# Kernel tuning notes

Hardware: AMD Instinct MI355X
Metric: run time of the kernel (lower is better)

## Reference

```python
"""One inference step (DEPTH layers) of a hybrid streaming encoder trunk.

Each layer: x <- x + W_out( sig(g_A) * SB(h) + sig(g_B) * RWKV7(h) ),  h = RMSNorm(x).
Both mixers read the same normalised input through ONE combined input projection whose
columns are partitioned into [A: q,k,v,z_A | merge gates g_A,g_B | B: r,k,v,w-lora,a-lora,z_B].
Mixer A = stick-breaking attention (16 heads x 64, strictly causal, no softmax, no positions).
Mixer B = RWKV-7 time mixing (16 heads x 64, data-dependent decay, vector-valued delta update),
          with a width-2 token shift on its projected columns.
Each branch is multiplied by a SiLU gate path (z_A / z_B), projected to D_MODEL, merged by
per-channel sigmoid gates, then one output projection. Final RMSNorm after the stack.

Inputs:
  x_prompt   (BATCH, SEQ, D_MODEL)        first SEQ frames of BATCH new streams
  x_sample   (DEC_BATCH, DEC_SEQ, D_MODEL) next frames of DEC_BATCH running streams
  cache_sb_k (DEPTH, DEC_BATCH, H_A, PAST_LEN, D_HEAD_A)  stick-breaking keys of past frames
  cache_sb_v (DEPTH, DEC_BATCH, H_A, PAST_LEN, D_HEAD_A)  stick-breaking values of past frames
  state_shift(DEPTH, DEC_BATCH, 1, C_SHIFT)  last projected RWKV row (token-shift buffer)
  state_wkv  (DEPTH, DEC_BATCH, H_B, D_HEAD_B, D_HEAD_B)  RWKV-7 matrix state (value x key)
  + weights (leading DEPTH axis) and final_norm_g (D_MODEL,)

Output tuple:
  (y_prompt (BATCH,SEQ,D_MODEL), y_sample (DEC_BATCH,DEC_SEQ,D_MODEL),
   k_prompt (DEPTH,BATCH,H_A,SEQ,D_HEAD_A), v_prompt (same),
   shift_prompt (DEPTH,BATCH,1,C_SHIFT), wkv_prompt (DEPTH,BATCH,H_B,D_HEAD_B,D_HEAD_B),
   k_sample (DEPTH,DEC_BATCH,H_A,DEC_SEQ,D_HEAD_A), v_sample (same),
   shift_sample (DEPTH,DEC_BATCH,1,C_SHIFT), wkv_sample (DEPTH,DEC_BATCH,H_B,D_HEAD_B,D_HEAD_B))
"""
import jax, jax.numpy as jnp
from jax import lax

D_MODEL = 1024
BATCH = 4
SEQ = 4096
DEPTH = 1
DEC_BATCH = 32
DEC_SEQ = 16
PAST_LEN = 1024

CHUNK = 64
Q_BLOCK = 2 * CHUNK
H_A = 16
D_HEAD_A = 64
D_A = H_A * D_HEAD_A
H_B = 16
D_HEAD_B = 64
D_B = H_B * D_HEAD_B
W_LORA = 64
A_LORA = 64
C_A = 4 * D_A
C_GATE = 2 * D_MODEL
C_SHIFT = 3 * D_B + W_LORA + A_LORA + D_B
N_IN = C_A + C_GATE + C_SHIFT
B_SPLITS = (D_B, 2 * D_B, 3 * D_B, 3 * D_B + W_LORA, 3 * D_B + W_LORA + A_LORA)
EPS = 1e-6
LNX_EPS = 64e-5


def _rmsnorm(x, g):
    xf = x.astype(jnp.float32)
    y = xf * lax.rsqrt(jnp.mean(xf * xf, axis=-1, keepdims=True) + EPS)
    return (y * g.astype(jnp.float32)).astype(x.dtype)


def _sb_attend(q, k, v, q_pos, k_pos):
    """Stick-breaking attention. q (B,H,Tq,Dh); k, v (B,H,Tk,Dh); q_pos (Tq,), k_pos (Tk,).
    A[t,s] = beta[t,s] * prod_{s<j<t} (1 - beta[t,j]), beta = sigmoid(q.k/sqrt(d)), s < t only."""
    z = jnp.einsum('bhqd,bhkd->bhqk', q.astype(jnp.float32), k.astype(jnp.float32)) * (D_HEAD_A ** -0.5)
    valid = k_pos[None, :] < q_pos[:, None]
    log_keep = jnp.where(valid, jax.nn.log_sigmoid(-z), 0.0)
    later = lax.cumsum(log_keep, axis=3, reverse=True) - log_keep
    weight = jnp.where(valid, jnp.exp(jax.nn.log_sigmoid(z) + later), 0.0)
    o = jnp.einsum('bhqk,bhkd->bhqd', weight, v.astype(jnp.float32))
    return o.astype(q.dtype)


def _sb_prompt(q, k, v):
    """Sweep 128-query blocks; block i reads only keys 0..end-1."""
    T = q.shape[2]
    outs = []
    for i in range(T // Q_BLOCK):
        start, end = i * Q_BLOCK, (i + 1) * Q_BLOCK
        outs.append(_sb_attend(q[:, :, start:end], k[:, :, :end], v[:, :, :end],
                               jnp.arange(start, end), jnp.arange(end)))
    return jnp.concatenate(outs, axis=2)


def _wkv_scan(r, w, k, v, kk, a, S0):
    """RWKV-7 per-token recurrence. inputs (B,T,H,N) float32, S0 (B,H,N,N) [value, key].
    S_t = S_{t-1} (diag(w_t) - kk_t^T (kk_t*a_t)) + v_t^T k_t ;  o_t = S_t r_t."""
    def step(S, inp):
        r_t, w_t, k_t, v_t, kk_t, a_t = inp
        sa = jnp.einsum('bhvk,bhk->bhv', S, -kk_t)
        S = (S * w_t[:, :, None, :] + sa[..., None] * (kk_t * a_t)[:, :, None, :]
             + v_t[..., None] * k_t[:, :, None, :])
        return S, jnp.einsum('bhvk,bhk->bhv', S, r_t)
    xs = (r.swapaxes(0, 1), w.swapaxes(0, 1), k.swapaxes(0, 1), v.swapaxes(0, 1),
          kk.swapaxes(0, 1), a.swapaxes(0, 1))
    S, o = lax.scan(step, S0, xs)
    return S, o.swapaxes(0, 1)


def _layer(x, shift_prev, k_past, v_past, wkv_prev, norm_g, w_in, mu_shift, w0, w2, a0, a2,
           k_k, k_a, r_k, lnx_g, lnx_b, w_o_a, w_o_b, w_out):
    B, T, _ = x.shape
    f32 = jnp.float32
    h = _rmsnorm(x, norm_g)
    proj = jnp.einsum('btd,dc->btc', h, w_in)
    p_a = proj[..., :C_A]
    p_gate = proj[..., C_A:C_A + C_GATE]
    p_b = proj[..., C_A + C_GATE:]

    q, k, v, z_a = jnp.split(p_a, 4, axis=-1)
    q = q.reshape(B, T, H_A, D_HEAD_A).transpose(0, 2, 1, 3)
    k = k.reshape(B, T, H_A, D_HEAD_A).transpose(0, 2, 1, 3)
    v = v.reshape(B, T, H_A, D_HEAD_A).transpose(0, 2, 1, 3)
    if k_past is None:
        o_a = _sb_prompt(q, k, v)
    else:
        past = k_past.shape[2]
        k_all = jnp.concatenate([k_past.astype(k.dtype), k], axis=2)
        v_all = jnp.concatenate([v_past.astype(v.dtype), v], axis=2)
        o_a = _sb_attend(q, k_all, v_all, past + jnp.arange(T), jnp.arange(past + T))
    o_a = o_a.transpose(0, 2, 1, 3).reshape(B, T, D_A)
    y_a = jnp.einsum('btc,cd->btd', o_a * jax.nn.silu(z_a), w_o_a)

    p_prev = jnp.concatenate([shift_prev.astype(p_b.dtype), p_b[:, :-1]], axis=1)
    p_mix = p_b + mu_shift * (p_prev - p_b)
    shift_new = p_b[:, -1:]
    r, kb, vb, lat_w, lat_a, z_b = jnp.split(p_mix, B_SPLITS, axis=-1)
    w_raw = -jax.nn.softplus(-(w0 + jnp.einsum('btr,rc->btc', jnp.tanh(lat_w), w2))) - 0.5
    decay = jnp.exp(-jnp.exp(w_raw.astype(f32)))
    a = jax.nn.sigmoid(a0 + jnp.einsum('btr,rc->btc', lat_a, a2))
    kk = (kb * k_k).reshape(B, T, H_B, D_HEAD_B).astype(f32)
    kk = kk / jnp.maximum(jnp.sqrt(jnp.sum(kk * kk, axis=-1, keepdims=True)), 1e-12)
    kb = kb * (1.0 + (a - 1.0) * k_a)
    r_h = r.reshape(B, T, H_B, D_HEAD_B).astype(f32)
    k_h = kb.reshape(B, T, H_B, D_HEAD_B).astype(f32)
    v_h = vb.reshape(B, T, H_B, D_HEAD_B).astype(f32)
    a_h = a.reshape(B, T, H_B, D_HEAD_B).astype(f32)
    w_h = decay.reshape(B, T, H_B, D_HEAD_B)
    wkv_new, o_b = _wkv_scan(r_h, w_h, k_h, v_h, kk, a_h, wkv_prev.astype(f32))
    mean = jnp.mean(o_b, axis=-1, keepdims=True)
    var = jnp.mean(jnp.square(o_b - mean), axis=-1, keepdims=True)
    o_b = ((o_b - mean) * lax.rsqrt(var + LNX_EPS)).reshape(B, T, D_B)
    o_b = o_b * lnx_g.astype(f32) + lnx_b.astype(f32)
    bonus = jnp.sum(r_h * k_h * r_k.astype(f32), axis=-1, keepdims=True) * v_h
    o_b = (o_b + bonus.reshape(B, T, D_B)).astype(x.dtype)
    y_b = jnp.einsum('btc,cd->btd', o_b * jax.nn.silu(z_b), w_o_b)

    g_a, g_b = jnp.split(jax.nn.sigmoid(p_gate), 2, axis=-1)
    y = jnp.einsum('btd,de->bte', g_a * y_a + g_b * y_b, w_out)
    return x + y, k, v, shift_new, wkv_new


def setup_inputs(seed: int = 0) -> dict:
    key = jax.random.key(seed)
    ks = jax.random.split(key, 24)
    nrm = lambda k, shape, s: jax.random.normal(k, shape, jnp.float32) * s
    L = DEPTH
    return {
        "x_prompt": nrm(ks[0], (BATCH, SEQ, D_MODEL), 1.0),
        "x_sample": nrm(ks[1], (DEC_BATCH, DEC_SEQ, D_MODEL), 1.0),
        "cache_sb_k": nrm(ks[2], (L, DEC_BATCH, H_A, PAST_LEN, D_HEAD_A), 1.0),
        "cache_sb_v": nrm(ks[3], (L, DEC_BATCH, H_A, PAST_LEN, D_HEAD_A), 1.0),
        "state_shift": nrm(ks[4], (L, DEC_BATCH, 1, C_SHIFT), 1.0),
        "state_wkv": nrm(ks[5], (L, DEC_BATCH, H_B, D_HEAD_B, D_HEAD_B), 0.5),
        "norm_g": 1.0 + nrm(ks[6], (L, D_MODEL), 0.02),
        "w_in": nrm(ks[7], (L, D_MODEL, N_IN), D_MODEL ** -0.5),
        "mu_shift": jax.random.uniform(ks[8], (L, C_SHIFT), jnp.float32),
        "w0": jax.random.uniform(ks[9], (L, D_B), jnp.float32, -4.0, 0.0),
        "w2": nrm(ks[10], (L, W_LORA, D_B), 0.1 * W_LORA ** -0.5),
        "a0": nrm(ks[11], (L, D_B), 0.1),
        "a2": nrm(ks[12], (L, A_LORA, D_B), 0.1 * A_LORA ** -0.5),
        "k_k": 0.85 + nrm(ks[13], (L, D_B), 0.02),
        "k_a": 1.0 + nrm(ks[14], (L, D_B), 0.02),
        "r_k": nrm(ks[15], (L, H_B, D_HEAD_B), 0.1),
        "lnx_g": 1.0 + nrm(ks[16], (L, D_B), 0.02),
        "lnx_b": nrm(ks[17], (L, D_B), 0.02),
        "w_o_a": nrm(ks[18], (L, D_A, D_MODEL), D_A ** -0.5),
        "w_o_b": nrm(ks[19], (L, D_B, D_MODEL), D_B ** -0.5),
        "w_out": nrm(ks[20], (L, D_MODEL, D_MODEL), D_MODEL ** -0.5),
        "final_norm_g": 1.0 + nrm(ks[21], (D_MODEL,), 0.02),
    }


def reference(x_prompt, x_sample, cache_sb_k, cache_sb_v, state_shift, state_wkv,
              norm_g, w_in, mu_shift, w0, w2, a0, a2, k_k, k_a, r_k, lnx_g, lnx_b,
              w_o_a, w_o_b, w_out, final_norm_g):
    xp, xs = x_prompt, x_sample
    B = xp.shape[0]
    kp_l, vp_l, sp_l, wp_l = [], [], [], []
    ks_l, vs_l, ss_l, ws_l = [], [], [], []
    for l in range(DEPTH):
        params = (norm_g[l], w_in[l], mu_shift[l], w0[l], w2[l], a0[l], a2[l], k_k[l], k_a[l],
                  r_k[l], lnx_g[l], lnx_b[l], w_o_a[l], w_o_b[l], w_out[l])
        zero_shift = jnp.zeros((B, 1, C_SHIFT), xp.dtype)
        zero_wkv = jnp.zeros((B, H_B, D_HEAD_B, D_HEAD_B), jnp.float32)
        xp, kp, vp, sp, wp = _layer(xp, zero_shift, None, None, zero_wkv, *params)
        xs, kss, vss, sss, wss = _layer(xs, state_shift[l], cache_sb_k[l], cache_sb_v[l],
                                        state_wkv[l], *params)
        kp_l.append(kp); vp_l.append(vp); sp_l.append(sp); wp_l.append(wp)
        ks_l.append(kss); vs_l.append(vss); ss_l.append(sss); ws_l.append(wss)
    y_prompt = _rmsnorm(xp, final_norm_g)
    y_sample = _rmsnorm(xs, final_norm_g)
    return (y_prompt, y_sample,
            jnp.stack(kp_l), jnp.stack(vp_l), jnp.stack(sp_l), jnp.stack(wp_l),
            jnp.stack(ks_l), jnp.stack(vs_l), jnp.stack(ss_l), jnp.stack(ws_l))
```

## Files before the change

### kernel.hip

```cpp
#include <hip/hip_runtime.h>
#include <hip/hip_cooperative_groups.h>
#include <cstdio>
#include <cstdint>
namespace cg = cooperative_groups;
__device__ __forceinline__ int lane_id_() { return (int)__builtin_amdgcn_mbcnt_hi(~0u, __builtin_amdgcn_mbcnt_lo(~0u, 0u)); }
#define TIDX (__builtin_amdgcn_readfirstlane((int)(threadIdx.x >> 6)) * 64 + lane_id_())

namespace pg8 {
#define PG8_LAS __attribute__((address_space(3)))
typedef unsigned short bf16_t;
typedef short bf16x8 __attribute__((ext_vector_type(8)));
typedef float f32x4 __attribute__((ext_vector_type(4)));
typedef unsigned u32x4 __attribute__((ext_vector_type(4)));
constexpr int BM = 256, BK = 64, HALF = 128, HTB = HALF * BK * 2  , STAGE_BYTES = 8 * HTB, NXCD = 8, WGM = 8;

__host__ __device__ __forceinline__ int lds_byte(int r, int c) { const int st = (r >> 4) * 2 + (c >> 5), rr = r & 15, cc = c & 31, ob = rr * 64 + cc * 2; return st * 1024 + (ob ^ (((ob >> 9) & 1) << 5)); }
__host__ __device__ __forceinline__ void stage_rc(int b, int& R, int& C) { const int st = b / 1024, sb = b % 1024, swz = sb ^ (((sb >> 9) & 1) << 5); R = (st >> 1) * 16 + swz / 64; C = (st & 1) * 32 + (swz % 64) / 2; }
__host__ __device__ __forceinline__ int perm32(int rho) { const int n = rho >> 4, i = rho & 15; return 8 * (i >> 2) + 4 * n + (i & 3); }

struct Unit { int pm, pn; };
struct Gemm { const bf16_t* A; const bf16_t* Bt; int M, N, K; };

struct StaticOrder {
    int nM, nN, nwg, G, c;
// ... 55 lines not shown
        PG8_WAIT_V(2); PG8_BAR;
        PG8_STAGE(PG8_SB(1, 0), cB + kstep, voffB); PG8_STAGE(PG8_SA(1, 0), cA + kstep, voffA); PG8_STAGE(PG8_SB(1, 1), cB + hstep + kstep, voffB);
        PG8_WAIT_V(6); PG8_BAR;
    } else {
        PG8_STAGE(PG8_SB(0, 0), cB, voffB); PG8_STAGE(PG8_SA(0, 0), cA, voffA); PG8_STAGE(PG8_SB(0, 1), cB + hstep, voffB); PG8_STAGE(PG8_SA(0, 1), cA + hstep, voffA);
        if (wr == 1) PG8_BAR;
        PG8_WAIT_V(4); PG8_BAR;
        PG8_STAGE(PG8_SB(1, 0), cB + kstep, voffB); PG8_STAGE(PG8_SA(1, 0), cA + kstep, voffA); PG8_STAGE(PG8_SB(1, 1), cB + hstep + kstep, voffB);
        PG8_WAIT_V(6); PG8_BAR;
    }
    for (;;) {
        const bool has_next = S.next(ui + 1, nxt);
        const char* nA = has_next ? (const char*)g.A + (size_t)nxt.pm * tstep : cA; const char* nB = has_next ? (const char*)g.Bt + (size_t)nxt.pn * tstep : cB;
        for (int t = 0; t < nt; t += 2) {
            const bool last = (t == nt - 2);
            const char* a1 = cA + (size_t)(t + 1) * kstep;
            const char* a2 = last ? nA : cA + (size_t)(t + 2) * kstep; const char* b2 = last ? nB : cB + (size_t)(t + 2) * kstep;
            const char* a3 = a2 + kstep; const char* b3 = b2 + kstep;
            if (last && has_next) S.a_ready(nxt);
            if constexpr (SP2) {
            PG8_LDB(B0, 0, 0); PG8_LDB(B1, 0, 1); PG8_SCHED; PG8_LDA(At, 0, 0); PG8_STAGE(PG8_SA(1, 1), a1 + hstep, voffA);
            PG8_WAIT_V(8); PG8_WAIT_L(0); PG8_BAR; PG8_MMA(0, 0, At, B0); PG8_MMA(0, 1, At, B1); PG8_BAR; PG8_SCHED;
            PG8_LDA(At, 0, 1); PG8_STAGE(PG8_SB(0, 0), b2, voffB); PG8_STAGE(PG8_SB(0, 1), b2 + hstep, voffB); PG8_STAGE(PG8_SA(0, 0), a2, voffA);
            PG8_WAIT_V(8); PG8_WAIT_L(0); PG8_BAR; PG8_MMA(1, 0, At, B0); PG8_MMA(1, 1, At, B1); PG8_BAR; PG8_SCHED;
            PG8_LDB(B0, 1, 0); PG8_LDB(B1, 1, 1); PG8_SCHED; PG8_LDA(At, 1, 0); PG8_STAGE(PG8_SA(0, 1), a2 + hstep, voffA);
            PG8_WAIT_V(8); PG8_WAIT_L(0); PG8_BAR; PG8_MMA(0, 0, At, B0); PG8_MMA(0, 1, At, B1); PG8_BAR; PG8_SCHED;
            PG8_LDA(At, 1, 1); PG8_STAGE(PG8_SB(1, 0), b3, voffB); PG8_STAGE(PG8_SB(1, 1), b3 + hstep, voffB); PG8_STAGE(PG8_SA(1, 0), a3, voffA);
            PG8_WAIT_V(8); PG8_WAIT_L(0); PG8_BAR; PG8_MMA(1, 0, At, B0); PG8_MMA(1, 1, At, B1); PG8_BAR; PG8_SCHED;
            } else {
            PG8_LDB(B0, 0, 0); PG8_SCHED; PG8_LDA(At, 0, 0); PG8_STAGE(PG8_SA(1, 1), a1 + hstep, voffA);
            PG8_WAIT_L(8); PG8_BAR; PG8_WAIT_L(0); PG8_MMA(0, 0, At, B0); PG8_BAR; PG8_SCHED;
            PG8_LDB(B1, 0, 1); PG8_STAGE(PG8_SB(0, 0), b2, voffB);
            PG8_BAR; PG8_WAIT_L(0); PG8_MMA(0, 1, At, B1); PG8_BAR;
            PG8_LDA(At, 0, 1); PG8_STAGE(PG8_SA(0, 0), a2, voffA);
            PG8_BAR; PG8_WAIT_L(0); PG8_MMA(1, 0, At, B0); PG8_BAR; PG8_SCHED;
            PG8_STAGE(PG8_SB(0, 1), b2 + hstep, voffB);
            PG8_WAIT_V(6); PG8_BAR; PG8_MMA(1, 1, At, B1); PG8_BAR;
            PG8_LDB(B0, 1, 0); PG8_SCHED; PG8_LDA(At, 1, 0); PG8_STAGE(PG8_SA(0, 1), a2 + hstep, voffA);
            PG8_WAIT_L(8); PG8_BAR; PG8_WAIT_L(0); PG8_MMA(0, 0, At, B0); PG8_BAR; PG8_SCHED;
            PG8_LDB(B1, 1, 1); PG8_STAGE(PG8_SB(1, 0), b3, voffB);
            PG8_BAR; PG8_WAIT_L(0); PG8_MMA(0, 1, At, B1); PG8_BAR;
            PG8_LDA(At, 1, 1); PG8_STAGE(PG8_SA(1, 0), a3, voffA);
            PG8_BAR; PG8_WAIT_L(0); PG8_MMA(1, 0, At, B0); PG8_BAR; PG8_SCHED;
            PG8_STAGE(PG8_SB(1, 1), b3 + hstep, voffB);
            PG8_WAIT_V(6); PG8_BAR; PG8_MMA(1, 1, At, B1); PG8_BAR;
            }
        }
        if constexpr (ALIGN_EPI) { if (wr == 0) PG8_BAR; }
        if constexpr (!Epi::AFTER_DRAIN) { E(acc, cur, wr, wc, fr, fq); S.done(cur); }
        if (!has_next) break;
#pragma unroll
        for (int a = 0; a < 2; ++a)
#pragma unroll
            for (int b = 0; b < 2; ++b)
#pragma unroll
                for (int m = 0; m < 4; ++m)
#pragma unroll
                    for (int n = 0; n < 2; ++n) acc[a][b][m][n] = (f32x4){0.f, 0.f, 0.f, 0.f};
        cur = nxt; cA = nA; cB = nB; ++ui;
        if constexpr (ALIGN_EPI) { if (wr == 1) PG8_BAR; }
    }
    PG8_WAIT_V(0);
    if constexpr (!ALIGN_EPI) { if (wr == 0) PG8_BAR; }
    PG8_BAR;
    if constexpr (Epi::AFTER_DRAIN) { E.fused(acc, cur, wr, wc, fr, fq, lds, wid, lane); S.done(cur); }
#undef PG8_SA
#undef PG8_SB
#undef PG8_STAGE
#undef PG8_LDA
#undef PG8_LDB
#undef PG8_MMA
#undef PG8_WAIT_V
#undef PG8_WAIT_L
#undef PG8_BAR
#undef PG8_SCHED
}
}


#define DI __device__ __forceinline__
typedef unsigned short bf16_t;
typedef short bf16x8 __attribute__((ext_vector_type(8)));
typedef float f32x4 __attribute__((ext_vector_type(4)));
typedef float f32x16 __attribute__((ext_vector_type(16)));
typedef unsigned u32x4 __attribute__((ext_vector_type(4)));
#define MFMA32(a, b, c) __builtin_amdgcn_mfma_f32_32x32x16_bf16((a), (b), (c), 0, 0, 0)
#define LAS __attribute__((address_space(3)))

constexpr int NT = 512;
constexpr int DM = 1024, MP = 16384, MT = 16896;
constexpr int NIN = 10368, NINP = 10496, CSH = 4224;
constexpr float EPS = 1e-6f, LNX_EPS = 64e-5f;
constexpr float QSCALE = 0.18033688011112042f;

constexpr size_t OUT_YP = 0, OUT_KP = 17301504, OUT_VP = 34078720, OUT_SHP = 50855936, OUT_WP = 50872832,
                 OUT_KS = 51134976, OUT_VS = 51659264, OUT_SHS = 52183552, OUT_WS = 52318720;

constexpr size_t SZ_ACT = (size_t)MT * 1024 * 2;
constexpr size_t WS_R1 = 0;
constexpr size_t WS_H = WS_R1, WS_WINT = WS_R1 + SZ_ACT, WS_SW = WS_R1;
constexpr size_t WS_R2 = (size_t)MT * 1024 * 4;
constexpr size_t WS_PB = WS_R2, WS_ORAW = WS_R2, WS_OB = WS_ORAW + (size_t)MT * 1024 * 4, WS_MG = WS_OB + SZ_ACT;
constexpr size_t WS_R3 = WS_R2 + (size_t)MT * CSH * 2;
constexpr size_t WS_QB = WS_R3, WS_X = WS_QB + SZ_ACT  , WS_BTL = WS_X + (size_t)MT * 256 * 2  , WS_SZA = WS_X + (size_t)MP * 1024 * 2;
static_assert(WS_BTL + (size_t)2048 * 256 * 2 <= WS_SZA, "LoRA buffers");
constexpr size_t WS_SR = WS_SZA + SZ_ACT, WS_SK = WS_SR + SZ_ACT, WS_SV = WS_SK + SZ_ACT, WS_SKK = WS_SV + SZ_ACT, WS_SB = WS_SKK + SZ_ACT;
constexpr size_t WS_SZB = WS_SB + SZ_ACT;
constexpr size_t WS_BONUS = WS_SZB + SZ_ACT;
constexpr size_t WS_WT = WS_BONUS + (size_t)MT * 16 * 4;
constexpr size_t WS_CTL = WS_WT + 3 * (size_t)1024 * 1024 * 2;
constexpr size_t WS_END = WS_CTL + 65536;
static_assert(WS_MG + SZ_ACT <= WS_R3, "R2 overflow");
static_assert(WS_WINT + (size_t)NINP * 1024 * 2 <= WS_R2, "R1 overflow");
static_assert(WS_END <= (size_t)512 * 1024 * 1024, "workspace");

constexpr int SMEM_BYTES = 147456;

struct Params { const float* in[22]; float* out; unsigned char* ws; };

DI float bf2f(bf16_t u) { return __uint_as_float((unsigned)u << 16); }
DI unsigned cvtpk(float lo, float hi) { unsigned r; asm volatile("v_cvt_pk_bf16_f32 %0, %1, %2" : "=v"(r) : "v"(lo), "v"(hi)); return r; }
DI bf16_t f2bf(float x) { return (bf16_t)(cvtpk(x, 0.f) & 0xffffu); }
DI float bflo(unsigned u) { return __uint_as_float(u << 16); }
DI float bfhi(unsigned u) { return __uint_as_float(u & 0xffff0000u); }
DI int crow(int i, int h) { return (i & 3) + 8 * (i >> 2) + 4 * h; }
DI float sigmoidf_(float x) { return 1.f / (1.f + __expf(-x)); }
DI uint4 pack8(f32x4 a, f32x4 b) { return make_uint4(cvtpk(a[0], a[1]), cvtpk(a[2], a[3]), cvtpk(b[0], b[1]), cvtpk(b[2], b[3])); }
DI float wave_sum(float x) {
#pragma unroll
  for (int o = 32; o > 0; o >>= 1) x += __shfl_xor(x, o);
  return x;
}
DI float sum16(float x) { x += __shfl_xor(x, 1); x += __shfl_xor(x, 2); x += __shfl_xor(x, 4); x += __shfl_xor(x, 8); return x; }
template <int CTRL> DI float dppf(float x) { return __builtin_bit_cast(float, __builtin_amdgcn_mov_dpp(__builtin_bit_cast(int, x), CTRL, 0xf, 0xf, true)); }
DI float row32_sum(float x) {
  x += dppf<0xB1>(x);
  x += dppf<0x4E>(x);
  x += dppf<0x124>(x);
  x += dppf<0x128>(x);
  const auto s = __builtin_amdgcn_permlane16_swap(__float_as_uint(x), __float_as_uint(x), false, false);
  return __uint_as_float(s[0]) + __uint_as_float(s[1]);
}
DI size_t hm_base(int row) {
  if (row < MP) { const int b = row >> 12, t = row & 4095; return ((size_t)(b * 16) * 4096 + t) * 64; }
  const int rs = row - MP, b = rs >> 4, t = rs & 15; return (size_t)MP * 1024 + ((size_t)(b * 16) * 16 + t) * 64;
}
DI size_t hm_hstride(int row) { return row < MP ? (size_t)4096 * 64 : (size_t)16 * 64; }

DI void p0_rmsnorm_rows(const Params& p, int item) {
  const int lane = TIDX & 63, wid = TIDX >> 6;
  const int row = item * 8 + wid;
  const float* x = row < MP ? p.in[0] + (size_t)row * DM : p.in[1] + (size_t)(row - MP) * DM;
  const float* g = p.in[6];
  float4 v[4]; float ss = 0.f;
#pragma unroll
  for (int i = 0; i < 4; ++i) { v[i] = *(const float4*)(x + i * 256 + lane * 4); ss += v[i].x * v[i].x + v[i].y * v[i].y + v[i].z * v[i].z + v[i].w * v[i].w; }
  ss = wave_sum(ss);
  const float inv = rsqrtf(ss * (1.f / DM) + EPS);
  bf16_t* H = (bf16_t*)(p.ws + WS_H) + (size_t)row * DM;
#pragma unroll
  for (int i = 0; i < 4; ++i) {
    const float4 gg = *(const float4*)(g + i * 256 + lane * 4);
    uint2 o; o.x = cvtpk(v[i].x * inv * gg.x, v[i].y * inv * gg.y); o.y = cvtpk(v[i].z * inv * gg.z, v[i].w * inv * gg.w);
    *(uint2*)(H + i * 256 + lane * 4) = o;
  }
}
DI void p0_transpose_tile(const float* src, bf16_t* dst, int N, int kt, int nt, float* lds) {
  const int tid = TIDX & 255;
  const int k0 = kt * 64, n0 = nt * 64;
#pragma unroll
  for (int i = 0; i < 4; ++i) {
    const int row = (tid >> 4) + 16 * i, c4 = (tid & 15) * 4;
    const float4 v = *(const float4*)(src + (size_t)(k0 + row) * N + n0 + c4);
    lds[row * 65 + c4 + 0] = v.x; lds[row * 65 + c4 + 1] = v.y; lds[row * 65 + c4 + 2] = v.z; lds[row * 65 + c4 + 3] = v.w;
  }
  __syncthreads();
  const int n = tid >> 2, kc = (tid & 3) * 16;
  unsigned w[8];
#pragma unroll
  for (int j = 0; j < 8; ++j) w[j] = cvtpk(lds[(kc + 2 * j) * 65 + n], lds[(kc + 2 * j + 1) * 65 + n]);
  uint4* d = (uint4*)(dst + (size_t)(n0 + n) * 1024 + k0 + kc);
  d[0] = make_uint4(w[0], w[1], w[2], w[3]); d[1] = make_uint4(w[4], w[5], w[6], w[7]);
  __syncthreads();
}
DI void phase0(const Params& p, char* smem) {
  if (blockIdx.x == 0) { unsigned* ctl = (unsigned*)(p.ws + WS_CTL); for (int i = TIDX; i < 16384; i += NT) ctl[i] = 0u; }
  {
    bf16_t* BL = (bf16_t*)(p.ws + WS_BTL);
    for (int i = blockIdx.x * NT + TIDX; i < 2048 * 256; i += gridDim.x * NT) {
      const int n = i >> 8, k = i & 255;
      float v = 0.f;
      if (n < 1024) { if (k < 64) v = p.in[10][(size_t)k * 1024 + n]; }
      else if (k >= 64 && k < 128) v = p.in[12][(size_t)(k - 64) * 1024 + (n - 1024)];
      BL[i] = f2bf(v);
    }
  }
  constexpr int N_ROWS = MT / 8, N_TIN = 16 * 162 / 2, N_TSQ = 256 / 2;
  constexpr int N_ITEMS = N_ROWS + N_TIN + 3 * N_TSQ;
  const int half = TIDX >> 8;
  float* scr = (float*)smem + half * (64 * 65);
  for (int it = blockIdx.x; it < N_ITEMS; it += gridDim.x) {
    if (it < N_ROWS) { p0_rmsnorm_rows(p, it); continue; }
    int j = it - N_ROWS;
    if (j < N_TIN) { const int t = 2 * j + half; p0_transpose_tile(p.in[7], (bf16_t*)(p.ws + WS_WINT), NIN, t / 162, t % 162, scr); continue; }
    j -= N_TIN;
    const int w = j / N_TSQ; const int t = 2 * (j % N_TSQ) + half;
    p0_transpose_tile(p.in[18 + w], (bf16_t*)(p.ws + WS_WT) + (size_t)w * 1024 * 1024, 1024, t >> 4, t & 15, scr);
  }
}

struct EpiP1 {
  static constexpr bool PERM = true, AFTER_DRAIN = false;
  Params p;
  DI void operator()(const pg8::f32x4 (&acc)[2][2][4][2], const pg8::Unit& u, int wr, int wc, int fr, int fq) const {
    const int colt = u.pn * 256;
    const int region = colt >> 10;
#pragma unroll
    for (int ai = 0; ai < 2; ++ai)
#pragma unroll
      for (int m = 0; m < 4; ++m) {
        const int row = u.pm * 256 + ai * 128 + wr * 64 + m * 16 + fr;
        const bool prompt = row < MP;
        const int rs = row - MP;
#pragma unroll
        for (int bj = 0; bj < 2; ++bj) {
          const int col = colt + bj * 128 + wc * 32 + 8 * fq;
          const f32x4 v0 = acc[ai][bj][m][0], v1 = acc[ai][bj][m][1];
          if (region >= 6) {
            const int pc = col - 6144;
            if (pc < CSH) {
              *(uint4*)((bf16_t*)(p.ws + WS_PB) + (size_t)row * CSH + pc) = pack8(v0, v1);
              float* so = nullptr;
              if (prompt) { if ((row & 4095) == 4095) so = p.out + OUT_SHP + (size_t)(row >> 12) * CSH + pc; }
              else if ((rs & 15) == 15) so = p.out + OUT_SHS + (size_t)(rs >> 4) * CSH + pc;
              if (so) { *(f32x4*)so = v0; *(f32x4*)(so + 4) = v1; }
            }
          } else if (region == 0) {
            *(uint4*)((bf16_t*)(p.ws + WS_QB) + (size_t)row * 1024 + col) = pack8(v0 * QSCALE, v1 * QSCALE);
          } else if (region == 1) {
            const int c = col - 1024, hh = c >> 6, d = c & 63;
            float* o = prompt ? p.out + OUT_KP + (((size_t)(row >> 12) * 16 + hh) * 4096 + (row & 4095)) * 64 + d
                              : p.out + OUT_KS + (((size_t)(rs >> 4) * 16 + hh) * 16 + (rs & 15)) * 64 + d;
            *(f32x4*)o = v0; *(f32x4*)(o + 4) = v1;
          } else if (region == 2) {
            const int c = col - 2048, hh = c >> 6, d = c & 63;
            float* o = prompt ? p.out + OUT_VP + (((size_t)(row >> 12) * 16 + hh) * 4096 + (row & 4095)) * 64 + d
                              : p.out + OUT_VS + (((size_t)(rs >> 4) * 16 + hh) * 16 + (rs & 15)) * 64 + d;
            *(f32x4*)o = v0; *(f32x4*)(o + 4) = v1;
          } else if (region == 3) {
            f32x4 a, b;
#pragma unroll
            for (int j = 0; j < 4; ++j) { a[j] = v0[j] * sigmoidf_(v0[j]); b[j] = v1[j] * sigmoidf_(v1[j]); }
            *(uint4*)((bf16_t*)(p.ws + WS_SZA) + (size_t)row * 1024 + (col - 3072)) = pack8(a, b);
          } else {
            f32x4 a, b;
#pragma unroll
            for (int j = 0; j < 4; ++j) { a[j] = sigmoidf_(v0[j]); b[j] = sigmoidf_(v1[j]); }
            *(uint4*)((bf16_t*)p.out + (size_t)row * 2048 + (col - 4096)) = pack8(a, b);
          }
        }
      }
  }
};
struct EpiGate {
  static constexpr bool PERM = true, AFTER_DRAIN = false;
  Params p; int goff; bool first;
  DI void operator()(const pg8::f32x4 (&acc)[2][2][4][2], const pg8::Unit& u, int wr, int wc, int fr, int fq) const {
    const bf16_t* G = (const bf16_t*)p.out; bf16_t* MG = (bf16_t*)(p.ws + WS_MG);
#pragma unroll
// ... 313 lines not shown
    if (SAMPLE && q >= 16) continue;
    const size_t o = (size_t)(row0 + q) * 1024 + hh * 64 + r;
    QB[o] = f2bf(z0[i] * bf2f(SZA[o]));
    QB[o + 32] = f2bf(z1[i] * bf2f(SZA[o + 32]));
  }
}

DI float row16_sum(float x) {
  x += dppf<0xB1>(x); x += dppf<0x4E>(x); x += dppf<0x124>(x); x += dppf<0x128>(x);
  return x;
}
DI void scan_wave(const Params& p, int shg, int slice, float* L) {
  const int lane = TIDX & 63, cc = lane & 15;
  const bool prompt = shg < 64;
  const int T = prompt ? 4096 : 16;
  const size_t base = prompt ? (size_t)shg * 4096 * 64 : (size_t)MP * 1024 + (size_t)(shg - 64) * 16 * 64;
  const int v = slice * 4 + (lane >> 4);
  const float* SW = (const float*)(p.ws + WS_SW) + base;
  const bf16_t* SARR = (const bf16_t*)(p.ws + WS_SR) + base;
  float* ORAW = (float*)(p.ws + WS_ORAW) + base;
  float4 S;
  float* wout;
  if (prompt) { S = make_float4(0.f, 0.f, 0.f, 0.f); wout = p.out + OUT_WP + ((size_t)shg * 64 + v) * 64 + 4 * cc; }
  else { S = *(const float4*)(p.in[5] + ((size_t)(shg - 64) * 64 + v) * 64 + 4 * cc); wout = p.out + OUT_WS + ((size_t)(shg - 64) * 64 + v) * 64 + 4 * cc; }
  const int nch = T / 8;
  const int dw0 = ((lane >> 4) * 6 + 2) * 64 + (lane & 15) * 4, dw1 = dw0 + 4 * 384;
  const int db = (lane >> 3) * 384 + (lane & 7) * 8;
  uint4 gw0, gw1, gr, gk, gv, gn, gb;
#define SCAN_GLOAD(ch) do { const float* w_ = SW + (size_t)(ch) * 512; gw0 = *(const uint4*)(w_ + lane * 4); gw1 = *(const uint4*)(w_ + 256 + lane * 4); \
    const bf16_t* a_ = SARR + (size_t)(ch) * 512 + lane * 8; gr = *(const uint4*)a_; gk = *(const uint4*)(a_ + SZ_ACT / 2); gv = *(const uint4*)(a_ + 2 * (SZ_ACT / 2)); \
    gn = *(const uint4*)(a_ + 3 * (SZ_ACT / 2)); gb = *(const uint4*)(a_ + 4 * (SZ_ACT / 2)); } while (0)
#define SCAN_PUT(slot, g) do { float* d_ = L + db + (slot) * 64; *(float4*)d_ = make_float4(bflo(g.x), bfhi(g.x), bflo(g.y), bfhi(g.y)); *(float4*)(d_ + 4) = make_float4(bflo(g.z), bfhi(g.z), bflo(g.w), bfhi(g.w)); } while (0)
#define SCAN_LSTORE() do { *(uint4*)(L + dw0) = gw0; *(uint4*)(L + dw1) = gw1; SCAN_PUT(4, gr); SCAN_PUT(3, gk); SCAN_PUT(5, gv); SCAN_PUT(0, gn); SCAN_PUT(1, gb); \
    asm volatile("s_waitcnt lgkmcnt(0)" ::: "memory"); } while (0)
  SCAN_GLOAD(0);
  asm volatile("s_waitcnt lgkmcnt(0)" ::: "memory");
  SCAN_LSTORE();
  for (int ch = 0; ch < nch; ++ch) {
    if (ch + 1 < nch) SCAN_GLOAD(ch + 1);
    float okeep = 0.f;
    const float* Lc = L + 4 * cc;
    float4 nk = *(const float4*)(Lc), bb = *(const float4*)(Lc + 64), ww = *(const float4*)(Lc + 128), kv = *(const float4*)(Lc + 192), rr = *(const float4*)(Lc + 256);
    float vt = L[320 + v];
#pragma unroll 4
    for (int st = 0; st < 8; ++st) {
      const int sn = ((st + 1) & 7) * 384;
      const float4 nk2 = *(const float4*)(Lc + sn), bb2 = *(const float4*)(Lc + sn + 64), ww2 = *(const float4*)(Lc + sn + 128);
      const float4 kv2 = *(const float4*)(Lc + sn + 192), rr2 = *(const float4*)(Lc + sn + 256);
      const float vt2 = L[sn + 320 + v];
      float d = (S.x * nk.x + S.y * nk.y) + (S.z * nk.z + S.w * nk.w);
      const float sa = row16_sum(d);
      S.x = S.x * ww.x + (sa * bb.x + vt * kv.x);
      S.y = S.y * ww.y + (sa * bb.y + vt * kv.y);
      S.z = S.z * ww.z + (sa * bb.z + vt * kv.z);
      S.w = S.w * ww.w + (sa * bb.w + vt * kv.w);
      float o = (S.x * rr.x + S.y * rr.y) + (S.z * rr.z + S.w * rr.w);
      o = row16_sum(o);
      okeep = (cc == st) ? o : okeep;
      nk = nk2; bb = bb2; ww = ww2; kv = kv2; rr = rr2; vt = vt2;
    }
    if (cc < 8) ORAW[(size_t)(ch * 8 + cc) * 64 + v] = okeep;
    asm volatile("s_waitcnt lgkmcnt(0)" ::: "memory");
    if (ch + 1 < nch) SCAN_LSTORE();
  }
  *(float4*)wout = S;
#undef SCAN_GLOAD
#undef SCAN_PUT
#undef SCAN_LSTORE
}

DI void sgroup_barrier(volatile LAS unsigned* cnt, unsigned target) {
  asm volatile("s_waitcnt lgkmcnt(0)" ::: "memory");
  if ((TIDX & 63) == 0) __hip_atomic_fetch_add((LAS unsigned*)cnt, 1u, __ATOMIC_RELAXED, __HIP_MEMORY_SCOPE_WORKGROUP);
  while (*cnt < target) __builtin_amdgcn_s_sleep(1);
  asm volatile("" ::: "memory");
}
DI void scan_group(const Params& p, int sh, int quarter, float* lds, volatile LAS unsigned* cnt, unsigned& nbar) {
  const int tid = TIDX & 255, lane = tid & 63, wid = tid >> 6, cc = lane & 15;
  const size_t base = (size_t)sh * 4096 * 64;
  const int v = quarter * 16 + wid * 4 + (lane >> 4);
  const float* SW = (const float*)(p.ws + WS_SW) + base;
  const bf16_t* SARR = (const bf16_t*)(p.ws + WS_SR) + base;
  float* ORAW = (float*)(p.ws + WS_ORAW) + base;
  float4 S = make_float4(0.f, 0.f, 0.f, 0.f);
  float4 gw; uint4 gb0, gb1, gb2;
  const int dstw = ((tid >> 4) * 6 + 2) * 64 + (tid & 15) * 4;
  const bf16_t* sb0; const bf16_t* sb1; const bf16_t* sb2; int db0, db1, db2;
  { const int idx = tid, arr = idx >> 7, c = idx & 127, slot = arr == 0 ? 4 : 3; sb0 = SARR + (size_t)arr * (SZ_ACT / 2) + c * 8; db0 = ((c >> 3) * 6 + slot) * 64 + (c & 7) * 8; }
  { const int idx = tid + 256, arr = idx >> 7, c = idx & 127, slot = arr == 2 ? 5 : 0; sb1 = SARR + (size_t)arr * (SZ_ACT / 2) + c * 8; db1 = ((c >> 3) * 6 + slot) * 64 + (c & 7) * 8; }
  { const int idx = (tid & 127) + 512, arr = 4, c = idx & 127; sb2 = SARR + (size_t)arr * (SZ_ACT / 2) + c * 8; db2 = ((c >> 3) * 6 + 1) * 64 + (c & 7) * 8; }
#define SG_GLOAD(ch) do { gw = *(const float4*)(SW + (size_t)(ch) * 1024 + tid * 4); gb0 = *(const uint4*)(sb0 + (size_t)(ch) * 1024); gb1 = *(const uint4*)(sb1 + (size_t)(ch) * 1024); \
    if (tid < 128) gb2 = *(const uint4*)(sb2 + (size_t)(ch) * 1024); } while (0)
#define SG_PUT(d_, g) do { *(float4*)(d_) = make_float4(bflo(g.x), bfhi(g.x), bflo(g.y), bfhi(g.y)); *(float4*)((d_) + 4) = make_float4(bflo(g.z), bfhi(g.z), bflo(g.w), bfhi(g.w)); } while (0)
#define SG_LSTORE(buf) do { float* L_ = lds + (buf) * (16 * 384); *(float4*)(L_ + dstw) = gw; SG_PUT(L_ + db0, gb0); SG_PUT(L_ + db1, gb1); if (tid < 128) SG_PUT(L_ + db2, gb2); } while (0)
  SG_GLOAD(0); SG_LSTORE(0); sgroup_barrier(cnt, 4u * (++nbar));
  for (int ch = 0; ch < 256; ++ch) {
    if (ch + 1 < 256) SG_GLOAD(ch + 1);
    const float* L = lds + (ch & 1) * (16 * 384);
    float okeep = 0.f;
    const float* Lc = L + 4 * cc;
    float4 nk = *(const float4*)(Lc), bb = *(const float4*)(Lc + 64), ww = *(const float4*)(Lc + 128), kv = *(const float4*)(Lc + 192), rr = *(const float4*)(Lc + 256);
    float vt = L[320 + v];
#pragma unroll 4
    for (int st = 0; st < 16; ++st) {
      const int sn = ((st + 1) & 15) * 384;
      const float4 nk2 = *(const float4*)(Lc + sn), bb2 = *(const float4*)(Lc + sn + 64), ww2 = *(const float4*)(Lc + sn + 128);
      const float4 kv2 = *(const float4*)(Lc + sn + 192), rr2 = *(const float4*)(Lc + sn + 256);
      const float vt2 = L[sn + 320 + v];
      float d = (S.x * nk.x + S.y * nk.y) + (S.z * nk.z + S.w * nk.w);
      const float sa = row16_sum(d);
      S.x = S.x * ww.x + (sa * bb.x + vt * kv.x);
      S.y = S.y * ww.y + (sa * bb.y + vt * kv.y);
      S.z = S.z * ww.z + (sa * bb.z + vt * kv.z);
      S.w = S.w * ww.w + (sa * bb.w + vt * kv.w);
      float o = (S.x * rr.x + S.y * rr.y) + (S.z * rr.z + S.w * rr.w);
      o = row16_sum(o);
      okeep = (cc == st) ? o : okeep;
      nk = nk2; bb = bb2; ww = ww2; kv = kv2; rr = rr2; vt = vt2;
    }
    ORAW[(size_t)(ch * 16 + cc) * 64 + v] = okeep;
    if (ch + 1 < 256) SG_LSTORE((ch + 1) & 1);
    sgroup_barrier(cnt, 4u * (++nbar));
  }
  *(float4*)(p.out + OUT_WP + ((size_t)sh * 64 + v) * 64 + 4 * cc) = S;
#undef SG_GLOAD
#undef SG_PUT
#undef SG_LSTORE
}

constexpr int NQ_ATT_P = 8192, NQ_ATT_S = 512, NQ_SCAN_S = 8192, NQ_DYN = NQ_ATT_P + NQ_ATT_S + NQ_SCAN_S;
DI int wave_grab(unsigned* ctr) { int v = 0; if ((TIDX & 63) == 0) v = (int)atomicAdd(ctr, 1u); return __builtin_amdgcn_readfirstlane(v); }
DI void phase2(const Params& p, char* smem) {
  __shared__ unsigned s_cnt;
  unsigned* ctl = (unsigned*)(p.ws + WS_CTL);
  const int wid = TIDX >> 6;
  if (TIDX == 0) s_cnt = 0u;
  __syncthreads();
  float* L = (float*)smem + wid * (8 * 384);
  if (wid < 4) {
    unsigned nbar = 0;
    for (int bu = blockIdx.x; bu < 256; bu += gridDim.x) scan_group(p, bu >> 2, bu & 3, (float*)smem + 8 * 8 * 384, (volatile LAS unsigned*)&s_cnt, nbar);
  }
  for (;;) {
    int u = wave_grab(&ctl[0]);
    if (u >= NQ_DYN) break;
    if (u < NQ_ATT_P) { attn_wave<false>(p, u >> 7, u & 127); continue; }
    u -= NQ_ATT_P;
    if (u < NQ_ATT_S) { attn_wave<true>(p, u, 0); continue; }
    u -= NQ_ATT_S;
    scan_wave(p, 64 + (u >> 4), u & 15, L);
  }
}

DI void phase2c(const Params& p) {
  const int tid = TIDX & 255, half = TIDX >> 8, c = tid * 4, hh = c >> 6;
  const float4 lg = *(const float4*)(p.in[16] + c), lb = *(const float4*)(p.in[17] + c);
  const float* ORAW = (const float*)(p.ws + WS_ORAW); const bf16_t* SV = (const bf16_t*)(p.ws + WS_SV);
  const bf16_t* SZB = (const bf16_t*)(p.ws + WS_SZB); const float* BONUS = (const float*)(p.ws + WS_BONUS);
  bf16_t* OB = (bf16_t*)(p.ws + WS_OB);
  for (int row = blockIdx.x * 2 + half; row < MT; row += gridDim.x * 2) {
    const size_t idx = hm_base(row) + hh * hm_hstride(row) + (c & 63);
    const float4 o = *(const float4*)(ORAW + idx);
    const float mean = sum16((o.x + o.y) + (o.z + o.w)) * (1.f / 64.f);
    const float dx = o.x - mean, dy = o.y - mean, dz = o.z - mean, dw = o.w - mean;
    const float var = sum16((dx * dx + dy * dy) + (dz * dz + dw * dw)) * (1.f / 64.f);
    const float inv = rsqrtf(var + LNX_EPS);
    const float bon = BONUS[(size_t)row * 16 + hh];
    const uint2 vv = *(const uint2*)(SV + idx), zz = *(const uint2*)(SZB + (size_t)row * 1024 + c);
    const float r0 = (dx * inv * lg.x + lb.x + bon * bflo(vv.x)) * bflo(zz.x);
    const float r1 = (dy * inv * lg.y + lb.y + bon * bfhi(vv.x)) * bfhi(zz.x);
    const float r2 = (dz * inv * lg.z + lb.z + bon * bflo(vv.y)) * bflo(zz.y);
    const float r3 = (dw * inv * lg.w + lb.w + bon * bfhi(vv.y)) * bfhi(zz.y);
    *(uint2*)(OB + (size_t)row * 1024 + c) = make_uint2(cvtpk(r0, r1), cvtpk(r2, r3));
  }
}

DI void phase4(const Params& p) {
  const int lane = TIDX & 63, wid = TIDX >> 6;
  const float* g = p.in[21];
  for (int row = blockIdx.x * 8 + wid; row < MT; row += gridDim.x * 8) {
    float* x = p.out + OUT_YP + (size_t)row * 1024;
    float4 v[4]; float ss = 0.f;
#pragma unroll
    for (int i = 0; i < 4; ++i) { v[i] = *(const float4*)(x + i * 256 + lane * 4); ss += v[i].x * v[i].x + v[i].y * v[i].y + v[i].z * v[i].z + v[i].w * v[i].w; }
    ss = wave_sum(ss);
    const float inv = rsqrtf(ss * (1.f / DM) + EPS);
#pragma unroll
    for (int i = 0; i < 4; ++i) {
      const float4 gg = *(const float4*)(g + i * 256 + lane * 4);
      *(float4*)(x + i * 256 + lane * 4) = make_float4(v[i].x * inv * gg.x, v[i].y * inv * gg.y, v[i].z * inv * gg.z, v[i].w * inv * gg.w);
    }
  }
}

#define XB_TMO      128
#define XB_XCNT(j)  (256  + 64 * (j))
#define XB_XSUB(j)  (1280 + 64 * (j))
#define XB_XGEN(j)  (2304 + 64 * (j))
#define XB_TOP      3328
#define XB_TOPGEN   3392
#define XCD_BAR_WORDS 3456
#define XB_SPIN_CAP (1u << 18)

__device__ __forceinline__ unsigned xb_ld(unsigned* p)              { return __hip_atomic_load(p, __ATOMIC_RELAXED, __HIP_MEMORY_SCOPE_AGENT); }
__device__ __forceinline__ unsigned xb_add(unsigned* p, unsigned v) { return __hip_atomic_fetch_add(p, v, __ATOMIC_RELAXED, __HIP_MEMORY_SCOPE_AGENT); }
__device__ __forceinline__ unsigned xb_xcc_id() { return (unsigned)__builtin_amdgcn_s_getreg((3 << 11) | 20) & 0xFu; }
#define XB_SPIN(cond, bar) do { unsigned _sp = 0; while (cond) { __builtin_amdgcn_s_sleep(1); \
    if ((++_sp & 255u) == 0u) { if (xb_ld(&(bar)[XB_TMO])) break; if (_sp > XB_SPIN_CAP) { atomicAdd(&(bar)[XB_TMO], 1u); break; } } } } while (0)

struct XcdBarrier {
    unsigned* bar; unsigned x;
    volatile LAS unsigned* st;
};

__device__ __forceinline__ XcdBarrier xcd_barrier_post(unsigned* bar, volatile LAS unsigned* st) {
    XcdBarrier b; b.bar = bar; b.x = xb_xcc_id(); b.st = st;
    if (TIDX == 0) (void)xb_add(&bar[XB_XCNT(b.x)], 1u);
    return b;
}
__device__ __forceinline__ void xcd_barrier_complete(unsigned* bar, unsigned x, unsigned& nloc, unsigned& nx) {
    const unsigned G = gridDim.x * gridDim.y * gridDim.z;
    unsigned sum, cnt, mine, sp = 0u;
    for (;;) {
        sum = 0u; cnt = 0u; mine = 0u;
#pragma unroll
        for (unsigned j = 0; j < 16; ++j) { const unsigned c = xb_ld(&bar[XB_XCNT(j)]); sum += c; cnt += (c > 0u) ? 1u : 0u; mine = (j == x) ? c : mine; }
        if (sum == G) break;
        __builtin_amdgcn_s_sleep(1);
        if ((++sp & 255u) == 0u) { if (xb_ld(&bar[XB_TMO])) break; if (sp > XB_SPIN_CAP) { atomicAdd(&bar[XB_TMO], 1u); break; } }
    }
    nloc = mine > 0u ? mine : 1u; nx = cnt > 0u ? cnt : 1u;
}

__device__ __forceinline__ void xcd_barrier(const XcdBarrier& b) {
    asm volatile("s_waitcnt vmcnt(0)" ::: "memory");
    __syncthreads();
    if (TIDX == 0) {
        unsigned* bar = b.bar;
        __builtin_amdgcn_s_waitcnt(0);
        unsigned nloc = b.st[0], nx = b.st[1];
        if (nloc == 0u) { xcd_barrier_complete(bar, b.x, nloc, nx); b.st[0] = nloc; b.st[1] = nx; }
        const unsigned old = xb_add(&bar[XB_XSUB(b.x)], 1u);
        const unsigned gen = old / nloc;
        if (old + 1u == (gen + 1u) * nloc) {
            __builtin_amdgcn_fence(__ATOMIC_RELEASE, "agent");
            asm volatile("s_waitcnt vmcnt(0)" ::: "memory");
            const unsigned og = xb_add(&bar[XB_TOP], 1u);
            const unsigned tg = og / nx;
            if (og + 1u == (tg + 1u) * nx) xb_add(&bar[XB_TOPGEN], 1u);
            else XB_SPIN(xb_ld(&bar[XB_TOPGEN]) == tg, bar);
            __builtin_amdgcn_fence(__ATOMIC_ACQUIRE, "agent");
            xb_add(&bar[XB_XGEN(b.x)], 1u);
            asm volatile("s_waitcnt vmcnt(0)" ::: "memory");
        } else {
            XB_SPIN(xb_ld(&bar[XB_XGEN(b.x)]) == gen, bar);
            __builtin_amdgcn_fence(__ATOMIC_ACQUIRE, "agent");
            asm volatile("s_waitcnt vmcnt(0)" ::: "memory");
        }
    }
    __syncthreads();
}

__global__ void __launch_bounds__(NT, 2) mega(Params p) {
  extern __shared__ __attribute__((aligned(16))) char smem[];
  cg::grid_group grid = cg::this_grid();
  phase0(p, smem);
  grid.sync();
  __shared__ unsigned xb_st[2];
  if (TIDX == 0) { xb_st[0] = 0u; xb_st[1] = 0u; }
  __syncthreads();
  (void)xcd_barrier_post((unsigned*)(p.ws + WS_CTL) + 8192, (volatile LAS unsigned*)xb_st);
#define XBAR() do { XcdBarrier xb_; xb_.bar = (unsigned*)(p.ws + WS_CTL) + 8192; xb_.x = xb_xcc_id(); xb_.st = (volatile LAS unsigned*)xb_st; xcd_barrier(xb_); } while (0)
  { EpiP1 E; E.p = p; run_gemm(smem, (const bf16_t*)(p.ws + WS_H), (const bf16_t*)(p.ws + WS_WINT), MT, NINP, E); }
  XBAR();
  phase_x(p);
  XBAR();
  { EpiLora E; E.p = p; run_gemm(smem, (const bf16_t*)(p.ws + WS_X), (const bf16_t*)(p.ws + WS_BTL), MT, 2048, E, 256); }
  XBAR();
  phase1c(p);
  XBAR();
  phase2(p, smem);
  XBAR();
  phase2c(p);
  XBAR();
  { EpiGate E; E.p = p; E.goff = 0; E.first = true; run_gemm(smem, (const bf16_t*)(p.ws + WS_QB), (const bf16_t*)(p.ws + WS_WT), MP, 1024, E); }
  small_gemm<0>(p, (const bf16_t*)(p.ws + WS_QB), (const bf16_t*)(p.ws + WS_WT));
  { EpiGate E; E.p = p; E.goff = 1024; E.first = false; run_gemm(smem, (const bf16_t*)(p.ws + WS_OB), (const bf16_t*)(p.ws + WS_WT) + (size_t)1024 * 1024, MP, 1024, E); }
  small_gemm<1>(p, (const bf16_t*)(p.ws + WS_OB), (const bf16_t*)(p.ws + WS_WT) + (size_t)1024 * 1024);
  XBAR();
  { EpiOut E; E.p = p; run_gemm(smem, (const bf16_t*)(p.ws + WS_MG), (const bf16_t*)(p.ws + WS_WT) + (size_t)2 * 1024 * 1024, MP, 1024, E); }
  small_gemm<2>(p, (const bf16_t*)(p.ws + WS_MG), (const bf16_t*)(p.ws + WS_WT) + (size_t)2 * 1024 * 1024);
  XBAR();
  phase4(p);
}

extern "C" void kernel_launch(void* const* d_in, const int* in_sizes, int n_in, void* d_out, int out_size, void* d_ws, size_t ws_size, hipStream_t stream) {
  static int grid_blocks = 0;
  if (grid_blocks == 0) {
    if (n_in != 22 || ws_size < WS_END) { fprintf(stderr, "kernel_launch: unexpected n_in %d / ws_size %zu (need %zu)\n", n_in, ws_size, (size_t)WS_END); grid_blocks = -1; return; }
    int dev = 0, cus = 0, per_cu = 0;
    (void)hipGetDevice(&dev);
    (void)hipDeviceGetAttribute(&cus, hipDeviceAttributeMultiprocessorCount, dev);
    (void)hipFuncSetAttribute((const void*)mega, hipFuncAttributeMaxDynamicSharedMemorySize, SMEM_BYTES);
    (void)hipOccupancyMaxActiveBlocksPerMultiprocessor(&per_cu, (const void*)mega, NT, SMEM_BYTES);
    (void)hipGetLastError();
    grid_blocks = cus;
  }
  if (grid_blocks < 0) return;
  Params p{};
  for (int i = 0; i < 22; ++i) p.in[i] = (const float*)d_in[i];
  p.out = (float*)d_out; p.ws = (unsigned char*)d_ws;
  void* args[] = {&p};
  hipError_t e = hipLaunchCooperativeKernel((const void*)mega, dim3(grid_blocks), dim3(NT), args, SMEM_BYTES, stream);
  if (e != hipSuccess) fprintf(stderr, "cooperative launch failed: %s (grid %d)\n", hipGetErrorString(e), grid_blocks);
}
```

Measured before the change: 1.484 ms.

## Restructure RWKV scan inner loop with packed math and batched DPP reductions

The serial wkv scan loop now uses packed two-wide float math. The second per-step row reduction is deferred and batched across four steps with DPP exchanges, and sched barriers interleave LDS loads with the first reduction. Scan waves get raised priority so the latency-bound recurrence is not starved by attention waves sharing the CU. The control-word clearing is split out, and phase0 moves behind the cheaper XCD barrier instead of the cooperative grid sync. Together these aim to shorten the critical serial scan path and the barrier cost, at the price of more complex lane-select logic.

Result: faster. 1.353 ms (-8.8%).

```diff
diff --git a/kernel.hip b/kernel.hip
--- a/kernel.hip
+++ b/kernel.hip
@@ -161,6 +161,7 @@
 typedef unsigned short bf16_t;
 typedef short bf16x8 __attribute__((ext_vector_type(8)));
 typedef float f32x4 __attribute__((ext_vector_type(4)));
+typedef float f32x2 __attribute__((ext_vector_type(2)));
 typedef float f32x16 __attribute__((ext_vector_type(16)));
 typedef unsigned u32x4 __attribute__((ext_vector_type(4)));
 #define MFMA32(a, b, c) __builtin_amdgcn_mfma_f32_32x32x16_bf16((a), (b), (c), 0, 0, 0)
@@ -263,7 +264,6 @@
   __syncthreads();
 }
 DI void phase0(const Params& p, char* smem) {
-  if (blockIdx.x == 0) { unsigned* ctl = (unsigned*)(p.ws + WS_CTL); for (int i = TIDX; i < 16384; i += NT) ctl[i] = 0u; }
   {
     bf16_t* BL = (bf16_t*)(p.ws + WS_BTL);
     for (int i = blockIdx.x * NT + TIDX; i < 2048 * 256; i += gridDim.x * NT) {
@@ -743,7 +743,8 @@
   const float* SW = (const float*)(p.ws + WS_SW) + base;
   const bf16_t* SARR = (const bf16_t*)(p.ws + WS_SR) + base;
   float* ORAW = (float*)(p.ws + WS_ORAW) + base;
-  float4 S = make_float4(0.f, 0.f, 0.f, 0.f);
+  f32x2 S01 = {0.f, 0.f}, S23 = {0.f, 0.f};
+  const bool b0 = (lane & 1) != 0, b1 = (lane & 2) != 0;
   float4 gw; uint4 gb0, gb1, gb2;
   const int dstw = ((tid >> 4) * 6 + 2) * 64 + (tid & 15) * 4;
   const bf16_t* sb0; const bf16_t* sb1; const bf16_t* sb2; int db0, db1, db2;
@@ -760,30 +761,51 @@
     const float* L = lds + (ch & 1) * (16 * 384);
     float okeep = 0.f;
     const float* Lc = L + 4 * cc;
-    float4 nk = *(const float4*)(Lc), bb = *(const float4*)(Lc + 64), ww = *(const float4*)(Lc + 128), kv = *(const float4*)(Lc + 192), rr = *(const float4*)(Lc + 256);
+    f32x4 nk = *(const f32x4*)(Lc), bb = *(const f32x4*)(Lc + 64), ww = *(const f32x4*)(Lc + 128), kv = *(const f32x4*)(Lc + 192), rr = *(const f32x4*)(Lc + 256);
     float vt = L[320 + v];
-#pragma unroll 4
-    for (int st = 0; st < 16; ++st) {
-      const int sn = ((st + 1) & 15) * 384;
-      const float4 nk2 = *(const float4*)(Lc + sn), bb2 = *(const float4*)(Lc + sn + 64), ww2 = *(const float4*)(Lc + sn + 128);
-      const float4 kv2 = *(const float4*)(Lc + sn + 192), rr2 = *(const float4*)(Lc + sn + 256);
-      const float vt2 = L[sn + 320 + v];
-      float d = (S.x * nk.x + S.y * nk.y) + (S.z * nk.z + S.w * nk.w);
-      const float sa = row16_sum(d);
-      S.x = S.x * ww.x + (sa * bb.x + vt * kv.x);
-      S.y = S.y * ww.y + (sa * bb.y + vt * kv.y);
-      S.z = S.z * ww.z + (sa * bb.z + vt * kv.z);
-      S.w = S.w * ww.w + (sa * bb.w + vt * kv.w);
-      float o = (S.x * rr.x + S.y * rr.y) + (S.z * rr.z + S.w * rr.w);
-      o = row16_sum(o);
-      okeep = (cc == st) ? o : okeep;
-      nk = nk2; bb = bb2; ww = ww2; kv = kv2; rr = rr2; vt = vt2;
+    f32x4 rrp = rr;
+    float po[4];
+#pragma unroll
+    for (int st = 0; st <= 16; ++st) {
+      if (st > 0) { const f32x2 o2 = S01 * rrp.xy + S23 * rrp.zw; po[(st - 1) & 3] = o2.x + o2.y; }
+      if (st > 0 && (st & 3) == 0) {
+        const float u0 = (b0 ? po[1] : po[0]) + dppf<0xB1>(b0 ? po[0] : po[1]);
+        const float u1 = (b0 ? po[3] : po[2]) + dppf<0xB1>(b0 ? po[2] : po[3]);
+        float w = (b1 ? u1 : u0) + dppf<0x4E>(b1 ? u0 : u1);
+        w += dppf<0x124>(w); w += dppf<0x128>(w);
+        okeep = ((cc >> 2) == (st >> 2) - 1) ? w : okeep;
+      }
+      if (st < 16) {
+        const int sn = ((st + 1) & 15) * 384;
+        const f32x2 d2 = S01 * nk.xy + S23 * nk.zw;
+        float x = d2.x + d2.y;
+        const f32x2 vt_2 = {vt, vt};
+        const f32x2 t01 = vt_2 * kv.xy, t23 = vt_2 * kv.zw;
+        __builtin_amdgcn_sched_barrier(0);
+        x += dppf<0xB1>(x);
+        const f32x4 nk2 = *(const f32x4*)(Lc + sn), bb2 = *(const f32x4*)(Lc + sn + 64);
+        __builtin_amdgcn_sched_barrier(0);
+        x += dppf<0x4E>(x);
+        const f32x4 ww2 = *(const f32x4*)(Lc + sn + 128), kv2 = *(const f32x4*)(Lc + sn + 192);
+        __builtin_amdgcn_sched_barrier(0);
+        x += dppf<0x124>(x);
+        const f32x4 rr2 = *(const f32x4*)(Lc + sn + 256);
+        const float vt2 = L[sn + 320 + v];
+        __builtin_amdgcn_sched_barrier(0);
+        x += dppf<0x128>(x);
+        __builtin_amdgcn_sched_barrier(0);
+        const f32x2 sa2 = {x, x};
+        S01 = S01 * ww.xy + (sa2 * bb.xy + t01);
+        S23 = S23 * ww.zw + (sa2 * bb.zw + t23);
+        rrp = rr;
+        nk = nk2; bb = bb2; ww = ww2; kv = kv2; rr = rr2; vt = vt2;
+      }
     }
     ORAW[(size_t)(ch * 16 + cc) * 64 + v] = okeep;
     if (ch + 1 < 256) SG_LSTORE((ch + 1) & 1);
     sgroup_barrier(cnt, 4u * (++nbar));
   }
-  *(float4*)(p.out + OUT_WP + ((size_t)sh * 64 + v) * 64 + 4 * cc) = S;
+  *(float4*)(p.out + OUT_WP + ((size_t)sh * 64 + v) * 64 + 4 * cc) = make_float4(S01.x, S01.y, S23.x, S23.y);
 #undef SG_GLOAD
 #undef SG_PUT
 #undef SG_LSTORE
@@ -800,7 +822,9 @@
   float* L = (float*)smem + wid * (8 * 384);
   if (wid < 4) {
     unsigned nbar = 0;
+    __builtin_amdgcn_s_setprio(3);
     for (int bu = blockIdx.x; bu < 256; bu += gridDim.x) scan_group(p, bu >> 2, bu & 3, (float*)smem + 8 * 8 * 384, (volatile LAS unsigned*)&s_cnt, nbar);
+    __builtin_amdgcn_s_setprio(0);
   }
   for (;;) {
     int u = wave_grab(&ctl[0]);
@@ -925,13 +949,15 @@
 __global__ void __launch_bounds__(NT, 2) mega(Params p) {
   extern __shared__ __attribute__((aligned(16))) char smem[];
   cg::grid_group grid = cg::this_grid();
-  phase0(p, smem);
+  if (blockIdx.x == 0) { unsigned* ctl = (unsigned*)(p.ws + WS_CTL); for (int i = TIDX; i < 16384; i += NT) ctl[i] = 0u; }
   grid.sync();
   __shared__ unsigned xb_st[2];
   if (TIDX == 0) { xb_st[0] = 0u; xb_st[1] = 0u; }
   __syncthreads();
   (void)xcd_barrier_post((unsigned*)(p.ws + WS_CTL) + 8192, (volatile LAS unsigned*)xb_st);
 #define XBAR() do { XcdBarrier xb_; xb_.bar = (unsigned*)(p.ws + WS_CTL) + 8192; xb_.x = xb_xcc_id(); xb_.st = (volatile LAS unsigned*)xb_st; xcd_barrier(xb_); } while (0)
+  phase0(p, smem);
+  XBAR();
   { EpiP1 E; E.p = p; run_gemm(smem, (const bf16_t*)(p.ws + WS_H), (const bf16_t*)(p.ws + WS_WINT), MT, NINP, E); }
   XBAR();
   phase_x(p);
```
